# Kernel optimization log

Hardware: AMD Instinct MI355X
Metric: run time of the kernel (lower is better)

The kernel has to match this reference:

```python
"""Hybrid bidirectional encoder trunk (DEPTH layers) applied with the same weights to two request groups.

Each layer:
  h = RMSNorm_pre(x)
  one combined input projection of h -> columns for
     mixer A: global GQA with per-head RMS-normalised q/k and 2-D axial rotary over the token grid
     mixer B: windowed GQA (|t-s| <= 128) with a learned per-head sink logit, 1-D rotary
     mixer C: Hawk/Griffin recurrent branch: centred width-4 depthwise conv -> bidirectional RG-LRU,
              multiplied by a GeLU gate branch
     per-channel merge gates (one D_MODEL-wide sigmoid gate per branch)
  each branch -> its own D_MODEL-wide projection, gated sum, one output projection
  x = x + RMSNorm_post(mixer_out)
  x = x + RMSNorm_post2(SquaredReLU-MLP(RMSNorm_pre2(x)))

Inputs : x_prompt (BATCH, SEQ, D_MODEL), x_sample (DEC_BATCH, DEC_SEQ, D_MODEL), per-layer weights stacked on a
         leading DEPTH axis.
Outputs: (y_prompt (BATCH, SEQ, D_MODEL), y_sample (DEC_BATCH, DEC_SEQ, D_MODEL)).
"""
import jax, jax.numpy as jnp
from jax import lax

D_MODEL = 2048
BATCH = 4
SEQ = 8192
DEPTH = 4
DEC_BATCH = 2
DEC_SEQ = 8192

HEAD_DIM = 128
A_HEADS = 8
A_KV = 2
B_HEADS = 8
B_KV = 2
C_WIDTH = 1024
C_BLOCKS = 8
C_BLOCK_W = C_WIDTH // C_BLOCKS
CONV_W = 4
LRU_C = 8.0
MIX_W = 1024
N_BRANCH = 3
FF = 4 * D_MODEL
WINDOW = 128
Q_BLOCK = 128
GRID_W = 64
ROPE_THETA = 10000.0
EPS = 1e-6

SPLIT_SIZES = (A_HEADS * HEAD_DIM, A_KV * HEAD_DIM, A_KV * HEAD_DIM,
               B_HEADS * HEAD_DIM, B_KV * HEAD_DIM, B_KV * HEAD_DIM,
               C_WIDTH, C_WIDTH, N_BRANCH * D_MODEL)
IN_W = 1024 + 256 + 256 + 1024 + 256 + 256 + 1024 + 1024 + 3 * 2048


def _rms_norm(x, g):
    xf = x.astype(jnp.float32)
    y = xf * lax.rsqrt(jnp.mean(jnp.square(xf), axis=-1, keepdims=True) + EPS)
    return (y * g.astype(jnp.float32)).astype(x.dtype)


def _rope_angles_1d(s):
    t = jnp.arange(s, dtype=jnp.float32)
    inv = ROPE_THETA ** (-jnp.arange(0, HEAD_DIM, 2, dtype=jnp.float32) / HEAD_DIM)
    return t[:, None] * inv[None, :]


def _rope_angles_axial(s):
    rows = s // GRID_W
    row = jnp.repeat(jnp.arange(rows, dtype=jnp.float32), GRID_W)
    col = jnp.tile(jnp.arange(GRID_W, dtype=jnp.float32), rows)
    half = HEAD_DIM // 2
    inv = ROPE_THETA ** (-jnp.arange(0, half, 2, dtype=jnp.float32) / half)
    return jnp.concatenate([row[:, None] * inv[None, :], col[:, None] * inv[None, :]], axis=-1)


def _apply_rope(x, ang):
    cos = jnp.cos(ang)[None, :, None, :]
    sin = jnp.sin(ang)[None, :, None, :]
    x1, x2 = jnp.split(x.astype(jnp.float32), 2, axis=-1)
    return jnp.concatenate([x1 * cos - x2 * sin, x2 * cos + x1 * sin], axis=-1).astype(x.dtype)


def _global_attention(q, k, v):
    b, s, h, d = q.shape
    kvh = k.shape[2]
    g = h // kvh
    nb = s // Q_BLOCK
    scale = d ** -0.5
    qb = q.reshape(b, nb, Q_BLOCK, kvh, g, d).transpose(1, 0, 2, 3, 4, 5)

    def block(qi):
        sc = jnp.einsum('bqhgd,bkhd->bhgqk', qi, k, preferred_element_type=jnp.float32) * scale
        p = jax.nn.softmax(sc, axis=-1)
        return jnp.einsum('bhgqk,bkhd->bqhgd', p.astype(v.dtype), v)

    o = lax.map(block, qb)
    return o.transpose(1, 0, 2, 3, 4, 5).reshape(b, s, h * d)


def _window_attention(q, k, v, sink):
    b, s, h, d = q.shape
    kvh = k.shape[2]
    g = h // kvh
    nb = s // Q_BLOCK
    scale = d ** -0.5
    pad = ((0, 0), (Q_BLOCK, Q_BLOCK), (0, 0), (0, 0))
    kp = jnp.pad(k, pad)
    vp = jnp.pad(v, pad)

    def bands(t):
        return jnp.concatenate(
            [t[:, o * Q_BLOCK: o * Q_BLOCK + s].reshape(b, nb, Q_BLOCK, kvh, d) for o in range(3)], axis=2)

    kb = bands(kp)
    vb = bands(vp)
    qb = q.reshape(b, nb, Q_BLOCK, kvh, g, d)
    sc = jnp.einsum('bnqhgd,bnkhd->bnhgqk', qb, kb, preferred_element_type=jnp.float32) * scale
    blk = jnp.arange(nb)[:, None, None] * Q_BLOCK
    qpos = blk + jnp.arange(Q_BLOCK)[None, :, None]
    kpos = blk - Q_BLOCK + jnp.arange(3 * Q_BLOCK)[None, None, :]
    valid = (jnp.abs(qpos - kpos) <= WINDOW) & (kpos >= 0) & (kpos < s)
    sc = jnp.where(valid[None, :, None, None], sc, -jnp.inf)
    sk = sink.astype(jnp.float32).reshape(kvh, g)[None, None, :, :, None, None]
    m = jnp.maximum(jnp.max(sc, axis=-1, keepdims=True), sk)
    e = jnp.exp(sc - m)
    p = e / (jnp.sum(e, axis=-1, keepdims=True) + jnp.exp(sk - m))
    o = jnp.einsum('bnhgqk,bnkhd->bnqhgd', p.astype(v.dtype), vb)
    return o.reshape(b, s, h * d)


def _lru_combine(c1, c2):
    a1, b1 = c1
    a2, b2 = c2
    return a1 * a2, a2 * b1 + b2


def _rglru_branch(xc, yc, conv_w, conv_b, gate_r_w, gate_r_b, gate_i_w, gate_i_b, lru_lambda):
    b, s, c = xc.shape
    left = CONV_W // 2
    xp = jnp.pad(xc, ((0, 0), (left, CONV_W - 1 - left), (0, 0)))
    u = conv_b
    for j in range(CONV_W):
        u = u + xp[:, j:j + s] * conv_w[j]
    ub = u.reshape(b, s, C_BLOCKS, C_BLOCK_W)
    uf = u.astype(jnp.float32)

    def direction(dd, reverse):
        r = jax.nn.sigmoid((jnp.einsum('bsnc,nce->bsne', ub, gate_r_w[dd]).reshape(b, s, c)
                            + gate_r_b[dd]).astype(jnp.float32))
        i = jax.nn.sigmoid((jnp.einsum('bsnc,nce->bsne', ub, gate_i_w[dd]).reshape(b, s, c)
                            + gate_i_b[dd]).astype(jnp.float32))
        log_a = LRU_C * r * jax.nn.log_sigmoid(lru_lambda[dd].astype(jnp.float32))
        a = jnp.exp(log_a)
        drive = jnp.sqrt(-jnp.expm1(2.0 * log_a)) * (i * uf)
        _, hs = lax.associative_scan(_lru_combine, (a, drive), axis=1, reverse=reverse)
        return hs

    hsum = direction(0, False) + direction(1, True)
    return (hsum * jax.nn.gelu(yc.astype(jnp.float32), approximate=True)).astype(xc.dtype)


def _mixer(h, p):
    b, s, _ = h.shape
    proj = h @ p['w_in']
    parts = []
    off = 0
    for sz in SPLIT_SIZES:
        parts.append(proj[..., off:off + sz])
        off += sz
    qa, ka, va, qb, kb, vb, xc, yc, gates = parts

    ang_ax = _rope_angles_axial(s)
    qa = _apply_rope(_rms_norm(qa.reshape(b, s, A_HEADS, HEAD_DIM), p['q_norm_a']), ang_ax)
    ka = _apply_rope(_rms_norm(ka.reshape(b, s, A_KV, HEAD_DIM), p['k_norm_a']), ang_ax)
    oa = _global_attention(qa, ka, va.reshape(b, s, A_KV, HEAD_DIM))

    ang_1d = _rope_angles_1d(s)
    qb = _apply_rope(qb.reshape(b, s, B_HEADS, HEAD_DIM), ang_1d)
    kb = _apply_rope(kb.reshape(b, s, B_KV, HEAD_DIM), ang_1d)
    ob = _window_attention(qb, kb, vb.reshape(b, s, B_KV, HEAD_DIM), p['sink_b'])

    oc = _rglru_branch(xc, yc, p['conv_w'], p['conv_b'], p['gate_r_w'], p['gate_r_b'],
                       p['gate_i_w'], p['gate_i_b'], p['lru_lambda'])

    g = jax.nn.sigmoid(gates.astype(jnp.float32)).astype(h.dtype).reshape(b, s, N_BRANCH, D_MODEL)
    wb = p['w_branch']
    merged = (g[:, :, 0] * (oa @ wb[0]) + g[:, :, 1] * (ob @ wb[1]) + g[:, :, 2] * (oc @ wb[2]))
    return merged @ p['w_out']


def _mlp(h, w_in, w_out):
    return jnp.square(jax.nn.relu(h @ w_in)) @ w_out


def _trunk(x, layers):
    for p in layers:
        x = x + _rms_norm(_mixer(_rms_norm(x, p['norm_mix_pre']), p), p['norm_mix_post'])
        x = x + _rms_norm(_mlp(_rms_norm(x, p['norm_ffn_pre']), p['w_ffn_in'], p['w_ffn_out']),
                          p['norm_ffn_post'])
    return x


def setup_inputs(seed: int = 0) -> dict:
    key = jax.random.key(seed)
    ks = jax.random.split(key, 24)
    f32 = jnp.float32
    nrm = lambda k, shape, scale: jax.random.normal(k, shape, f32) * scale
    gain = lambda k, shape: 1.0 + 0.05 * jax.random.normal(k, shape, f32)
    a_c = jax.random.uniform(ks[14], (DEPTH, 2, C_WIDTH), f32, 0.9, 0.999)
    a0 = a_c ** (1.0 / LRU_C)
    lru_lambda = jnp.log(a0) - jnp.log1p(-a0)
    return {
        'x_prompt': jax.random.normal(ks[0], (BATCH, SEQ, D_MODEL), f32),
        'x_sample': jax.random.normal(ks[1], (DEC_BATCH, DEC_SEQ, D_MODEL), f32),
        'norm_mix_pre': gain(ks[2], (DEPTH, D_MODEL)),
        'norm_mix_post': gain(ks[3], (DEPTH, D_MODEL)),
        'norm_ffn_pre': gain(ks[4], (DEPTH, D_MODEL)),
        'norm_ffn_post': gain(ks[5], (DEPTH, D_MODEL)),
        'w_in': nrm(ks[6], (DEPTH, D_MODEL, IN_W), D_MODEL ** -0.5),
        'q_norm_a': gain(ks[7], (DEPTH, HEAD_DIM)),
        'k_norm_a': gain(ks[8], (DEPTH, HEAD_DIM)),
        'sink_b': nrm(ks[9], (DEPTH, B_HEADS), 0.5),
        'conv_w': nrm(ks[10], (DEPTH, CONV_W, C_WIDTH), CONV_W ** -0.5),
        'conv_b': nrm(ks[11], (DEPTH, C_WIDTH), 0.01),
        'gate_r_w': nrm(ks[12], (DEPTH, 2, C_BLOCKS, C_BLOCK_W, C_BLOCK_W), C_BLOCK_W ** -0.5),
        'gate_r_b': nrm(ks[13], (DEPTH, 2, C_WIDTH), 0.01),
        'gate_i_w': nrm(ks[15], (DEPTH, 2, C_BLOCKS, C_BLOCK_W, C_BLOCK_W), C_BLOCK_W ** -0.5),
        'gate_i_b': nrm(ks[16], (DEPTH, 2, C_WIDTH), 0.01),
        'lru_lambda': lru_lambda,
        'w_branch': nrm(ks[17], (DEPTH, N_BRANCH, MIX_W, D_MODEL), MIX_W ** -0.5),
        'w_out': nrm(ks[18], (DEPTH, D_MODEL, D_MODEL), D_MODEL ** -0.5),
        'w_ffn_in': nrm(ks[19], (DEPTH, D_MODEL, FF), D_MODEL ** -0.5),
        'w_ffn_out': nrm(ks[20], (DEPTH, FF, D_MODEL), FF ** -0.5),
    }


def reference(x_prompt, x_sample, norm_mix_pre, norm_mix_post, norm_ffn_pre, norm_ffn_post, w_in,
              q_norm_a, k_norm_a, sink_b, conv_w, conv_b, gate_r_w, gate_r_b, gate_i_w, gate_i_b,
              lru_lambda, w_branch, w_out, w_ffn_in, w_ffn_out):
    layers = [dict(norm_mix_pre=norm_mix_pre[l], norm_mix_post=norm_mix_post[l],
                   norm_ffn_pre=norm_ffn_pre[l], norm_ffn_post=norm_ffn_post[l],
                   w_in=w_in[l], q_norm_a=q_norm_a[l], k_norm_a=k_norm_a[l], sink_b=sink_b[l],
                   conv_w=conv_w[l], conv_b=conv_b[l], gate_r_w=gate_r_w[l], gate_r_b=gate_r_b[l],
                   gate_i_w=gate_i_w[l], gate_i_b=gate_i_b[l], lru_lambda=lru_lambda[l],
                   w_branch=w_branch[l], w_out=w_out[l], w_ffn_in=w_ffn_in[l], w_ffn_out=w_ffn_out[l])
              for l in range(DEPTH)]
    y_prompt = _trunk(x_prompt, layers)
    y_sample = _trunk(x_sample, layers)
    return (y_prompt, y_sample)
```

## Files before the change

kernel.hip:

```cpp
#include <hip/hip_runtime.h>
#include <cstdio>
#include <cstdint>

#ifndef PH_MASK
#define PH_MASK 0xFFF
#endif
#ifndef SUBMASK
#define SUBMASK 7
#endif
#ifndef SD_A
#define SD_A 2
#endif
#ifndef SD_B
#define SD_B 1
#endif
#ifndef DUP_MASK
#define DUP_MASK 0
#endif
#define NREP(i) (1 + ((DUP_MASK >> (i)) & 1))
#ifndef MK_SINGLE
#define MK_SINGLE 1
#endif

#define LAS __attribute__((address_space(3)))
#define GAS __attribute__((address_space(1)))
#define CAS __attribute__((address_space(4)))
typedef unsigned short bf16;
typedef short bf16x8 __attribute__((ext_vector_type(8)));
typedef short s16x4 __attribute__((ext_vector_type(4)));
typedef float f32x4 __attribute__((ext_vector_type(4)));
typedef float f32x2 __attribute__((ext_vector_type(2)));
typedef float f32x16 __attribute__((ext_vector_type(16)));
typedef unsigned u32x4 __attribute__((ext_vector_type(4)));
typedef unsigned u32x2 __attribute__((ext_vector_type(2)));

constexpr int DM = 2048, SEQ = 8192, NTOK = 49152, TC = 16384, NCHUNK = 3, DEPTH = 4;
constexpr int INW = 11264, PWD = 5120, GWD = 6144, FFD = 8192, MWD = 1024, HD = 128;
constexpr int QA_OFF = 0, KA_OFF = 1024, VA_OFF = 1280, QB_OFF = 1536, KB_OFF = 2560, VB_OFF = 2816, XC_OFF = 3072, YC_OFF = 4096;
constexpr int NPROMPT_TOK = 32768;
constexpr float EPS = 1e-6f;
constexpr int LC = 32, NTCH = SEQ / LC;

constexpr size_t MiB = 1u << 20;
constexpr size_t WS_CTL = 0, CTL_ZERO_BYTES = 1 * MiB;
constexpr size_t WS_WIN = 2 * MiB;
constexpr size_t WS_WBR = 46 * MiB;
constexpr size_t WS_WOUT = 58 * MiB;
constexpr size_t WS_W1 = 66 * MiB;
constexpr size_t WS_W2 = 98 * MiB;
constexpr size_t WS_WG = 130 * MiB;
constexpr size_t WS_SUM = 131 * MiB;
constexpr size_t WS_CAR = 139 * MiB;
constexpr size_t WS_BRS = 143 * MiB;
constexpr size_t WS_H = 727 * MiB;
constexpr size_t WS_P = 271 * MiB;
constexpr size_t WS_G = 431 * MiB;
constexpr size_t WS_O = 623 * MiB;
constexpr size_t WS_TAB1 = 719 * MiB;
constexpr size_t WS_TABA = 723 * MiB;
constexpr size_t WS_END = 919 * MiB;
constexpr int CW_BAR = 4096;

constexpr int LDS_BYTES = 147456;
constexpr int MISC_OFF = 143360;

__device__ __forceinline__ unsigned cvt_pk_bf16(float lo, float hi) { unsigned r; asm volatile("v_cvt_pk_bf16_f32 %0, %1, %2" : "=v"(r) : "v"(lo), "v"(hi)); return r; }
__device__ __forceinline__ float bf_lo(unsigned w) { return __uint_as_float(w << 16); }
__device__ __forceinline__ float bf_hi(unsigned w) { return __uint_as_float(w & 0xffff0000u); }
__device__ __forceinline__ float bf2f(bf16 b) { return __uint_as_float(((unsigned)b) << 16); }
__device__ __forceinline__ float fast_sigmoid(float v) { return __builtin_amdgcn_rcpf(1.0f + __builtin_amdgcn_exp2f(-1.4426950408889634f * v)); }
__device__ __forceinline__ float wave_sum(float v, int lane) {
#pragma unroll
    for (int o = 1; o < 64; o <<= 1) v += __int_as_float(__builtin_amdgcn_ds_bpermute((lane ^ o) << 2, __float_as_int(v)));
    return v;
}

__device__ const double ROPE_F1[64] = {
1.59154943091895346e-01, 1.37822502603982849e-01, 1.19349370211248862e-01, 1.03352296618434064e-01, 8.94994016088910133e-02, 7.75032887553740585e-02, 6.71150830052272551e-02, 5.81192674418762462e-02,
5.03292121044697269e-02, 4.35833029420947638e-02, 3.77415888468699103e-02, 3.26828760272190911e-02, 2.83022152813622411e-02, 2.45087241866802648e-02, 2.12237020815031856e-02, 1.83789966569160986e-02,
1.59154943091895339e-02, 1.37822502603982842e-02, 1.19349370211248869e-02, 1.03352296618434060e-02, 8.94994016088910202e-03, 7.75032887553740654e-03, 6.71150830052272551e-03, 5.81192674418762427e-03,
5.03292121044697286e-03, 4.35833029420947656e-03, 3.77415888468699086e-03, 3.26828760272190893e-03, 2.83022152813622403e-03, 2.45087241866802661e-03, 2.12237020815031847e-03, 1.83789966569160995e-03,
1.59154943091895335e-03, 1.37822502603982846e-03, 1.19349370211248865e-03, 1.03352296618434069e-03, 8.94994016088910115e-04, 7.75032887553740654e-04, 6.71150830052272508e-04, 5.81192674418762427e-04,
5.03292121044697243e-04, 4.35833029420947678e-04, 3.77415888468699086e-04, 3.26828760272190871e-04, 2.83022152813622381e-04, 2.45087241866802661e-04, 2.12237020815031847e-04, 1.83789966569160984e-04,
1.59154943091895346e-04, 1.37822502603982835e-04, 1.19349370211248871e-04, 1.03352296618434063e-04, 8.94994016088910088e-05, 7.75032887553740654e-05, 6.71150830052272508e-05, 5.81192674418762400e-05,
5.03292121044697243e-05, 4.35833029420947644e-05, 3.77415888468699120e-05, 3.26828760272190871e-05, 2.83022152813622381e-05, 2.45087241866802641e-05, 2.12237020815031861e-05, 1.83789966569160984e-05 };
__device__ const double ROPE_FA[32] = {
1.59154943091895346e-01, 1.19349370211248862e-01, 8.94994016088910133e-02, 6.71150830052272551e-02, 5.03292121044697269e-02, 3.77415888468699103e-02, 2.83022152813622411e-02, 2.12237020815031856e-02,
1.59154943091895339e-02, 1.19349370211248869e-02, 8.94994016088910202e-03, 6.71150830052272551e-03, 5.03292121044697286e-03, 3.77415888468699086e-03, 2.83022152813622403e-03, 2.12237020815031847e-03,
1.59154943091895335e-03, 1.19349370211248865e-03, 8.94994016088910115e-04, 6.71150830052272508e-04, 5.03292121044697243e-04, 3.77415888468699086e-04, 2.83022152813622381e-04, 2.12237020815031847e-04,
1.59154943091895346e-04, 1.19349370211248871e-04, 8.94994016088910088e-05, 6.71150830052272508e-05, 5.03292121044697243e-05, 3.77415888468699120e-05, 2.83022152813622381e-05, 2.12237020815031861e-05 };

namespace pg8 {
typedef unsigned short bf16_t;
constexpr int BM = 256, BK = 64, HALF = 128, HTB = HALF * BK * 2, STAGE_BYTES = 8 * HTB, NXCD = 8, WGM = 8;
// ... 496 lines not shown
    for (int j = 0; j < 8; ++j) { const f32x4 gg = gr[64 * j]; u32x2 w; w.x = cvt_pk_bf16(v[j].x * rstd * gg.x, v[j].y * rstd * gg.y); w.y = cvt_pk_bf16(v[j].z * rstd * gg.z, v[j].w * rstd * gg.w); o8[64 * j] = w; }
}
template <bool SECOND>
__device__ __forceinline__ void resid_norm_row(const float* yrow, const float* xold, float* xout, const float* g1, const float* g2, bf16* hrow, int lane) {
    const f32x4* yr = (const f32x4*)yrow + lane; const f32x4* xr = (const f32x4*)xold + lane; const f32x4* g1r = (const f32x4*)g1 + lane;
    f32x4 v[8]; float s = 0.f;
#pragma unroll
    for (int j = 0; j < 8; ++j) { v[j] = yr[64 * j]; s += (v[j].x * v[j].x + v[j].y * v[j].y) + (v[j].z * v[j].z + v[j].w * v[j].w); }
    const float rstd = 1.0f / sqrtf(wave_sum(s, lane) * (1.0f / DM) + EPS);
    float s2 = 0.f;
#pragma unroll
    for (int j = 0; j < 8; ++j) { const f32x4 gg = g1r[64 * j]; const f32x4 xo = xr[64 * j]; v[j] = xo + v[j] * rstd * gg; ((f32x4*)xout + lane)[64 * j] = v[j];
        s2 += (v[j].x * v[j].x + v[j].y * v[j].y) + (v[j].z * v[j].z + v[j].w * v[j].w); }
    if constexpr (SECOND) {
        const float rstd2 = 1.0f / sqrtf(wave_sum(s2, lane) * (1.0f / DM) + EPS);
        const f32x4* g2r = (const f32x4*)g2 + lane; u32x2* o8 = (u32x2*)hrow + lane;
#pragma unroll
        for (int j = 0; j < 8; ++j) { const f32x4 gg = g2r[64 * j]; u32x2 w; w.x = cvt_pk_bf16(v[j].x * rstd2 * gg.x, v[j].y * rstd2 * gg.y); w.y = cvt_pk_bf16(v[j].z * rstd2 * gg.z, v[j].w * rstd2 * gg.w); o8[64 * j] = w; }
    }
}

__device__ __forceinline__ void krope_token(bf16* prow, const f32x2* taba, const f32x2* tab1, const float* kn, int lane) {
    const f32x2 csa = taba[lane], cs1 = tab1[lane];
    const float kg1 = kn[lane], kg2 = kn[64 + lane];
#pragma unroll
    for (int h = 0; h < 2; ++h) {
        bf16* p = prow + KA_OFF + h * HD;
        const float x1 = bf2f(p[lane]), x2 = bf2f(p[64 + lane]);
        const float rstd = 1.0f / sqrtf(wave_sum(x1 * x1 + x2 * x2, lane) * (1.0f / HD) + EPS);
        const float y1 = x1 * rstd * kg1, y2 = x2 * rstd * kg2;
        const float o1 = y1 * csa.x - y2 * csa.y, o2 = y2 * csa.x + y1 * csa.y;
        p[lane] = (bf16)(cvt_pk_bf16(o1, o1) & 0xffffu); p[64 + lane] = (bf16)(cvt_pk_bf16(o2, o2) & 0xffffu);
    }
#pragma unroll
    for (int h = 0; h < 2; ++h) {
        bf16* p = prow + KB_OFF + h * HD;
        const float x1 = bf2f(p[lane]), x2 = bf2f(p[64 + lane]);
        const float o1 = x1 * cs1.x - x2 * cs1.y, o2 = x2 * cs1.x + x1 * cs1.y;
        p[lane] = (bf16)(cvt_pk_bf16(o1, o1) & 0xffffu); p[64 + lane] = (bf16)(cvt_pk_bf16(o2, o2) & 0xffffu);
    }
}
__device__ __forceinline__ void rope_tables(f32x2* tab1, f32x2* taba, int gtid, int nthr) {
    for (int i = gtid; i < SEQ * 64; i += nthr) {
        const int pos = i >> 6, j = i & 63;
        const double rev1 = (double)pos * ROPE_F1[j];
        const double reva = (double)(j < 32 ? (pos >> 6) : (pos & 63)) * ROPE_FA[j & 31];
        const float f1 = (float)(rev1 - __builtin_floor(rev1)), fa = (float)(reva - __builtin_floor(reva));
        tab1[i] = (f32x2){__builtin_amdgcn_cosf(f1), __builtin_amdgcn_sinf(f1)};
        taba[i] = (f32x2){__builtin_amdgcn_cosf(fa), __builtin_amdgcn_sinf(fa)};
    }
}

struct CParams { const float* conv_w; const float* conv_b; const float* gate_r_b; const float* gate_i_b; const float* lam; const bf16* WG; };
template <int PASS>
__device__ __forceinline__ void c_unit(LAS unsigned char* lds, const bf16* P, bf16* OC, const CParams& cp, f32x2* SUM, const float* CAR, int seq, int tc, int nb) {
    constexpr int UP = 136;
    LAS bf16* U = (LAS bf16*)lds;
    LAS float* AD = (LAS float*)(lds + 16384);
    int tid_ = threadIdx.x; asm volatile("" : "+v"(tid_));
    const int tid = tid_, wave = tid >> 6, lane = tid & 63;
    {
        const int t = tid >> 4, c8 = (tid & 15) * 8, cg = nb * 128 + c8, ts = tc * LC + t;
        float u8[8];
        { const f32x4 b0 = *(const f32x4*)(cp.conv_b + cg), b1 = *(const f32x4*)(cp.conv_b + cg + 4); u8[0] = b0.x; u8[1] = b0.y; u8[2] = b0.z; u8[3] = b0.w; u8[4] = b1.x; u8[5] = b1.y; u8[6] = b1.z; u8[7] = b1.w; }
#pragma unroll
        for (int j = 0; j < 4; ++j) { const int tt = ts - 2 + j;
            if (tt >= 0 && tt < SEQ) {
                const u32x4 xw = *(const u32x4*)(P + (size_t)(seq * SEQ + tt) * PWD + XC_OFF + cg);
                const f32x4 w0 = *(const f32x4*)(cp.conv_w + j * MWD + cg), w1 = *(const f32x4*)(cp.conv_w + j * MWD + cg + 4);
                u8[0] += bf_lo(xw.x) * w0.x; u8[1] += bf_hi(xw.x) * w0.y; u8[2] += bf_lo(xw.y) * w0.z; u8[3] += bf_hi(xw.y) * w0.w;
                u8[4] += bf_lo(xw.z) * w1.x; u8[5] += bf_hi(xw.z) * w1.y; u8[6] += bf_lo(xw.w) * w1.z; u8[7] += bf_hi(xw.w) * w1.w; } }
        u32x4 w; w.x = cvt_pk_bf16(u8[0], u8[1]); w.y = cvt_pk_bf16(u8[2], u8[3]); w.z = cvt_pk_bf16(u8[4], u8[5]); w.w = cvt_pk_bf16(u8[6], u8[7]);
        *(LAS u32x4*)(U + t * UP + c8) = w;
    }
    __syncthreads();
    {
        const int dd = wave >> 2, q = wave & 3, r = lane & 31, h = lane >> 5;
        const bf16* wrp = cp.WG + ((size_t)((dd * 2 + 0) * 8 + nb) * 128 + 32 * q + r) * 128 + 8 * h;
        const bf16* wip = cp.WG + ((size_t)((dd * 2 + 1) * 8 + nb) * 128 + 32 * q + r) * 128 + 8 * h;
        f32x16 accr = {}, acci = {};
#pragma unroll
        for (int ks = 0; ks < 8; ++ks) {
            const bf16x8 af = *(const LAS bf16x8*)(U + r * UP + 16 * ks + 8 * h);
            const bf16x8 br = *(const bf16x8*)(wrp + 16 * ks), bi = *(const bf16x8*)(wip + 16 * ks);
            accr = __builtin_amdgcn_mfma_f32_32x32x16_bf16(af, br, accr, 0, 0, 0);
            acci = __builtin_amdgcn_mfma_f32_32x32x16_bf16(af, bi, acci, 0, 0, 0);
        }
        const int ch = 32 * q + r, cg = nb * 128 + ch;
        const float rb = cp.gate_r_b[dd * MWD + cg], ib = cp.gate_i_b[dd * MWD + cg], lam = cp.lam[dd * MWD + cg];
        const float el = __builtin_amdgcn_exp2f(-1.4426950408889634f * lam);
        const float ls8 = -8.0f * (lam > 3.0f ? el * (1.0f - el * (0.5f - el * (1.0f / 3.0f))) : 0.6931471805599453f * __builtin_amdgcn_logf(1.0f + el));
        LAS float* pa = AD + (dd * 2 + 0) * (32 * 128) + ch; LAS float* pd = AD + (dd * 2 + 1) * (32 * 128) + ch;
#pragma unroll
        for (int reg = 0; reg < 16; ++reg) {
            const int tt = (reg & 3) + 8 * (reg >> 2) + 4 * h;
            const float rr = fast_sigmoid(accr[reg] + rb), ii = fast_sigmoid(acci[reg] + ib);
            const float la = ls8 * rr;
            const float av = __builtin_amdgcn_exp2f(1.4426950408889634f * la);
            const float x2 = 2.0f * la;
            const float om = fabsf(x2) < 0.25f ? -x2 * (1.0f + x2 * (0.5f + x2 * ((1.0f / 6.0f) + x2 * ((1.0f / 24.0f) + x2 * ((1.0f / 120.0f) + x2 * (1.0f / 720.0f)))))) : 1.0f - av * av;
            const float uf = bf2f(U[tt * UP + ch]);
            pa[tt * 128] = av; pd[tt * 128] = sqrtf(om) * (ii * uf);
        }
    }
    __syncthreads();
    if (tid < 256) {
        const int dd = tid >> 7, ch = tid & 127, cg = nb * 128 + ch;
        LAS float* pa = AD + (dd * 2 + 0) * (32 * 128) + ch; LAS float* pd = AD + (dd * 2 + 1) * (32 * 128) + ch;
        const size_t si = ((size_t)(seq * NTCH + tc) * 2 + dd) * MWD + cg;
        if constexpr (PASS == 1) {
            float hh = 0.f, pp = 1.f;
#pragma unroll 8
            for (int s = 0; s < LC; ++s) { const int t = dd ? LC - 1 - s : s; const float av = pa[t * 128], dv = pd[t * 128]; hh = av * hh + dv; pp *= av; }
            SUM[si] = (f32x2){pp, hh};
        } else {
            float hh = CAR[si];
#pragma unroll 8
            for (int s = 0; s < LC; ++s) { const int t = dd ? LC - 1 - s : s; const float av = pa[t * 128], dv = pd[t * 128]; hh = av * hh + dv; pa[t * 128] = hh; }
        }
    }
    if constexpr (PASS == 3) {
        __syncthreads();
        const int t = tid >> 4, c8 = (tid & 15) * 8, cg = nb * 128 + c8; const size_t row = (size_t)(seq * SEQ + tc * LC + t);
        const u32x4 yw = *(const u32x4*)(P + row * PWD + YC_OFF + cg);
        const float y[8] = {bf_lo(yw.x), bf_hi(yw.x), bf_lo(yw.y), bf_hi(yw.y), bf_lo(yw.z), bf_hi(yw.z), bf_lo(yw.w), bf_hi(yw.w)};
        const LAS float* hf = AD + t * 128 + c8; const LAS float* hb = AD + 2 * (32 * 128) + t * 128 + c8;
        float o[8];
#pragma unroll
        for (int j = 0; j < 8; ++j) { const float z = 0.7978845608028654f * (y[j] + 0.044715f * y[j] * y[j] * y[j]);
            const float ge = y[j] * fast_sigmoid(2.0f * z);
            o[j] = (hf[j] + hb[j]) * ge; }
        u32x4 w; w.x = cvt_pk_bf16(o[0], o[1]); w.y = cvt_pk_bf16(o[2], o[3]); w.z = cvt_pk_bf16(o[4], o[5]); w.w = cvt_pk_bf16(o[6], o[7]);
        *(u32x4*)(OC + row * MWD + cg) = w;
    }
    __syncthreads();
}

__device__ __forceinline__ void phase_c2(LAS unsigned char* lds, const f32x2* SUM, float* CAR, int G, int bx) {
    int tid_ = threadIdx.x; asm volatile("" : "+v"(tid_));
    const int tid = tid_, seg = tid >> 6, lane = tid & 63;
    LAS f32x2* SEG = (LAS f32x2*)lds;
    for (int lgi = bx; lgi < 64; lgi += G) {
        const int seq = lgi >> 5, dd = (lgi >> 4) & 1, cg = (lgi & 15) * 64 + lane;
        const long step = dd ? -(long)(2 * MWD) : (long)(2 * MWD);
        const int tc0 = dd ? NTCH - 1 - seg * 32 : seg * 32;
        const f32x2* sp = SUM + ((size_t)(seq * NTCH + tc0) * 2 + dd) * MWD + cg;
        float* cp = CAR + ((size_t)(seq * NTCH + tc0) * 2 + dd) * MWD + cg;
        float pp = 1.f, hh = 0.f;
#pragma unroll 8
        for (int k = 0; k < 32; ++k) { const f32x2 s = sp[k * step]; hh = s.x * hh + s.y; pp *= s.x; }
        SEG[seg * 64 + lane] = (f32x2){pp, hh};
        __syncthreads();
        float carry = 0.f;
        for (int sg = 0; sg < seg; ++sg) { const f32x2 v = SEG[sg * 64 + lane]; carry = v.x * carry + v.y; }
#pragma unroll 8
        for (int k = 0; k < 32; ++k) { const f32x2 s = sp[k * step]; cp[k * step] = carry; carry = s.x * carry + s.y; }
        __syncthreads();
    }
}

__global__ void __launch_bounds__(512, 2) mk_fwd(Args args) {
    extern __shared__ __attribute__((aligned(16))) unsigned char lds_raw[];
    LAS unsigned char* lds = (LAS unsigned char*)lds_raw;
    {
        volatile LAS unsigned* MISC = (volatile LAS unsigned*)(lds + MISC_OFF);
        for (int u = threadIdx.x; u < (LDS_BYTES - MISC_OFF) / 4; u += 512) MISC[u] = 0u;
        __syncthreads();
    }
#if MK_SINGLE
    XcdBarrier bar = xcd_barrier_post((unsigned*)(args.ws + WS_CTL) + CW_BAR, (volatile LAS unsigned*)(lds + MISC_OFF) + 8);
#define GRID_BAR() xcd_barrier(bar)
#else
#define GRID_BAR() do {} while (0)
#endif
    const int lo = args.lo, hi = args.hi;
    int step = 0;
#define RUN(k) (lo <= (k) && (k) < hi)
#define SEAM(k) do { if (RUN((k) + 1)) GRID_BAR(); } while (0)
#define PHASE_ENTER() int tid = threadIdx.x; asm volatile("" : "+v"(tid)); int bx = blockIdx.x; asm volatile("" : "+s"(bx)); int G = gridDim.x; asm volatile("" : "+s"(G)); const int NGW = G * 8; (void)NGW; \
    const int lane = tid & 63, wave = __builtin_amdgcn_readfirstlane(tid >> 6), gw = bx * 8 + wave; \
    const CAS Args* ap = (const CAS Args*)__builtin_amdgcn_kernarg_segment_ptr(); asm volatile("" : "+s"(ap)); \
    unsigned char* ws = ap->ws; float* out = ap->out; (void)lane; (void)gw; (void)out; \
    bf16* const P = (bf16*)(ws + WS_P); float* const Y = (float*)(ws + WS_P); bf16* const GT = (bf16*)(ws + WS_G); bf16* const O = (bf16*)(ws + WS_O); bf16* const HID = (bf16*)(ws + WS_G); \
    (void)P; (void)Y; (void)GT; (void)O; (void)HID

    for (int l = 0; l < DEPTH; ++l) {
        { const int k = step++; if (RUN(k) && ((PH_MASK >> 0) & 1)) { PHASE_ENTER(); for (int rep_ = 0; rep_ < NREP(0); ++rep_) phase_weights(ap, ws, l, lds, gw, NGW, wave, lane);
            if (l == 0) {
                rope_tables((f32x2*)(ws + WS_TAB1), (f32x2*)(ws + WS_TABA), bx * 512 + tid, G * 512);
                const float* g = ap->in[2];
                for (int row = gw; row < NTOK; row += NGW) norm_row_to_bf16(x_in_row(ap->in[0], ap->in[1], row), g, (bf16*)(ws + WS_H) + (size_t)row * DM, lane); }
            SEAM(k); } }
        for (int c = 0; c < NCHUNK; ++c) {
            const int row0 = c * TC;
            #define HC ((bf16*)(ws + WS_H) + (size_t)c * TC * DM)
            { const int k = step++; if (RUN(k) && ((PH_MASK >> 2) & 1)) { PHASE_ENTER();
                pg8::Gemm g{HC, (bf16*)(ws + WS_WIN), DM}; pg8::StaticOrder S; S.init(TC, INW, G, bx); pg8::EpiIn E{P, GT};
                for (int rep_ = 0; rep_ < NREP(2); ++rep_) pg8::gemm_phase<pg8::EpiIn, pg8::StaticOrder>(lds, g, S, E);
                SEAM(k); } }
            { const int k = step++; if (RUN(k) && ((PH_MASK >> 3) & 1)) { PHASE_ENTER();
                const float* kn = ap->in[8] + (size_t)l * HD;
                for (int m = gw; m < TC; m += NGW) { const int pos = m & (SEQ - 1); krope_token(P + (size_t)m * PWD, (const f32x2*)(ws + WS_TABA) + pos * 64, (const f32x2*)(ws + WS_TAB1) + pos * 64, kn, lane); }
                CParams cp{ap->in[10] + (size_t)l * 4 * MWD, ap->in[11] + (size_t)l * MWD, ap->in[13] + (size_t)l * 2 * MWD, ap->in[15] + (size_t)l * 2 * MWD, ap->in[16] + (size_t)l * 2 * MWD, (bf16*)(ws + WS_WG)};
                for (int rep_ = 0; rep_ < NREP(3); ++rep_) for (int u = bx; u < 2 * NTCH * 8; u += G) { const int nb = u & 7, tc = (u >> 3) & (NTCH - 1), seq = u >> 11; c_unit<1>(lds, P, nullptr, cp, (f32x2*)(ws + WS_SUM), (float*)(ws + WS_CAR), seq, tc, nb); }
                SEAM(k); } }
            { const int k = step++; if (RUN(k) && ((PH_MASK >> 4) & 1)) { PHASE_ENTER(); for (int rep_ = 0; rep_ < NREP(4); ++rep_) phase_c2(lds, (f32x2*)(ws + WS_SUM), (float*)(ws + WS_CAR), G, bx); SEAM(k); } }
            { const int k = step++; if (RUN(k) && ((PH_MASK >> 5) & 1)) {
                if (SUBMASK & 1) { PHASE_ENTER(); const int xcd = bx & 7, rank = bx >> 3, nrank = G >> 3; for (int rep_ = 0; rep_ < NREP(12); ++rep_) for (int i = rank; i < 64; i += nrank) {
                    const int seq = xcd >> 2, kvh = (xcd >> 1) & 1, head = kvh * 4 + (xcd & 1) * 2 + (i >> 5), qb = i & 31;
                    const bf16* Qb = P + (size_t)(seq * SEQ + qb * 256) * PWD + QA_OFF + head * HD;
                    const bf16* Kh = P + (size_t)(seq * SEQ) * PWD + KA_OFF + kvh * HD; const bf16* Vh = P + (size_t)(seq * SEQ) * PWD + VA_OFF + kvh * HD;
                    att::attn_unit<0, SD_A>(Qb, Kh, Vh, O + (size_t)(seq * SEQ + qb * 256) * MWD + head * HD, SEQ / 64, 0, 0.f, (char*)lds_raw, (const f32x2*)(ws + WS_TABA) + qb * 256 * 64, ap->in[7] + (size_t)l * HD);
                } }
                if (SUBMASK & 2) { PHASE_ENTER(); const int xcd = bx & 7, rank = bx >> 3, nrank = G >> 3; for (int rep_ = 0; rep_ < NREP(13); ++rep_) for (int i = rank; i < 64; i += nrank) {
                    const int seq = xcd >> 2, kvh = (xcd >> 1) & 1, head = kvh * 4 + (xcd & 1) * 2 + (i >> 5), qb = i & 31;
                    const int k0 = (qb == 0) ? 0 : qb * 256 - 128, k1 = (qb == 31) ? SEQ : qb * 256 + 384;
                    const bf16* Qb = P + (size_t)(seq * SEQ + qb * 256) * PWD + QB_OFF + head * HD;
                    const bf16* Kh = P + (size_t)(seq * SEQ + k0) * PWD + KB_OFF + kvh * HD; const bf16* Vh = P + (size_t)(seq * SEQ + k0) * PWD + VB_OFF + kvh * HD;
                    att::attn_unit<1, SD_B>(Qb, Kh, Vh, O + (size_t)TC * MWD + (size_t)(seq * SEQ + qb * 256) * MWD + head * HD, (k1 - k0) / 64, qb * 256 - k0, ap->in[9][l * 8 + head], (char*)lds_raw, (const f32x2*)(ws + WS_TAB1) + qb * 256 * 64, nullptr);
                } }
                if (SUBMASK & 4) { PHASE_ENTER();
                CParams cp{ap->in[10] + (size_t)l * 4 * MWD, ap->in[11] + (size_t)l * MWD, ap->in[13] + (size_t)l * 2 * MWD, ap->in[15] + (size_t)l * 2 * MWD, ap->in[16] + (size_t)l * 2 * MWD, (bf16*)(ws + WS_WG)};
                for (int rep_ = 0; rep_ < NREP(14); ++rep_) for (int u = bx; u < 2 * NTCH * 8; u += G) { const int nb = u & 7, tc = (u >> 3) & (NTCH - 1), seq = u >> 11; c_unit<3>(lds, P, O + (size_t)2 * TC * MWD, cp, (f32x2*)(ws + WS_SUM), (float*)(ws + WS_CAR), seq, tc, nb); } }
                SEAM(k); } }
            { const int k = step++; if (RUN(k) && ((PH_MASK >> 6) & 1)) { PHASE_ENTER();
                pg8::Gemm g{O, (bf16*)(ws + WS_WBR), MWD}; pg8::BranchOrder S; S.base.init(TC, DM, G, bx); S.npanel = TC / 256;
                pg8::EpiBr E{GT, HC, (float*)(ws + WS_BRS) + (size_t)bx * 65536};
                for (int rep_ = 0; rep_ < NREP(6); ++rep_) pg8::gemm_phase<pg8::EpiBr, pg8::BranchOrder>(lds, g, S, E);
                SEAM(k); } }
            { const int k = step++; if (RUN(k) && ((PH_MASK >> 7) & 1)) { PHASE_ENTER();
                pg8::Gemm g{HC, (bf16*)(ws + WS_WOUT), DM}; pg8::StaticOrder S; S.init(TC, DM, G, bx); pg8::EpiF32 E{Y, DM};
                for (int rep_ = 0; rep_ < NREP(7); ++rep_) pg8::gemm_phase<pg8::EpiF32, pg8::StaticOrder>(lds, g, S, E);
                SEAM(k); } }
            { const int k = step++; if (RUN(k) && ((PH_MASK >> 8) & 1)) { PHASE_ENTER();
                const float* g1 = ap->in[3] + (size_t)l * DM; const float* g2 = ap->in[4] + (size_t)l * DM;
                for (int m = gw; m < TC; m += NGW) { const int row = row0 + m; const float* xo = (l == 0) ? x_in_row(ap->in[0], ap->in[1], row) : out + (size_t)row * DM;
                    resid_norm_row<true>(Y + (size_t)m * DM, xo, out + (size_t)row * DM, g1, g2, HC + (size_t)m * DM, lane); }
                SEAM(k); } }
            { const int k = step++; if (RUN(k) && ((PH_MASK >> 9) & 1)) { PHASE_ENTER();
                pg8::Gemm g{HC, (bf16*)(ws + WS_W1), DM}; pg8::StaticOrder S; S.init(TC, FFD, G, bx); pg8::EpiRelu2 E{HID, FFD};
                for (int rep_ = 0; rep_ < NREP(9); ++rep_) pg8::gemm_phase<pg8::EpiRelu2, pg8::StaticOrder>(lds, g, S, E);
                SEAM(k); } }
            { const int k = step++; if (RUN(k) && ((PH_MASK >> 10) & 1)) { PHASE_ENTER();
                pg8::Gemm g{HID, (bf16*)(ws + WS_W2), FFD}; pg8::StaticOrder S; S.init(TC, DM, G, bx); pg8::EpiF32 E{Y, DM};
                for (int rep_ = 0; rep_ < NREP(10); ++rep_) pg8::gemm_phase<pg8::EpiF32, pg8::StaticOrder>(lds, g, S, E);
                SEAM(k); } }
            { const int k = step++; if (RUN(k) && ((PH_MASK >> 11) & 1)) { PHASE_ENTER();
                const float* g1 = ap->in[5] + (size_t)l * DM;
                if (l + 1 < DEPTH) { const float* g2 = ap->in[2] + (size_t)(l + 1) * DM;
                    for (int m = gw; m < TC; m += NGW) { const int row = row0 + m; resid_norm_row<true>(Y + (size_t)m * DM, out + (size_t)row * DM, out + (size_t)row * DM, g1, g2, HC + (size_t)m * DM, lane); } }
                else { for (int m = gw; m < TC; m += NGW) { const int row = row0 + m; resid_norm_row<false>(Y + (size_t)m * DM, out + (size_t)row * DM, out + (size_t)row * DM, g1, nullptr, nullptr, lane); } }
                SEAM(k); } }
        }
    }
#undef RUN
#undef SEAM
}
constexpr int NSTEPS = DEPTH * (1 + NCHUNK * 10);

extern "C" void kernel_launch(void* const* d_in, const int* in_sizes, int n_in, void* d_out, int out_size, void* d_ws, size_t ws_size, hipStream_t stream) {
    static int grid = 0;
    if (grid == 0) {
        if (n_in != 21 || out_size != NTOK * DM || ws_size < WS_END) { fprintf(stderr, "kernel_launch: unexpected shapes (n_in %d out %d ws %zu)\n", n_in, out_size, ws_size); grid = -1; return; }
        int dev = 0, cus = 0, per_cu = 0;
        if (hipGetDevice(&dev) != hipSuccess || hipDeviceGetAttribute(&cus, hipDeviceAttributeMultiprocessorCount, dev) != hipSuccess) { grid = -1; return; }
        if (hipFuncSetAttribute((const void*)mk_fwd, hipFuncAttributeMaxDynamicSharedMemorySize, LDS_BYTES) != hipSuccess) { fprintf(stderr, "kernel_launch: hipFuncSetAttribute failed\n"); grid = -1; return; }
        if (hipOccupancyMaxActiveBlocksPerMultiprocessor(&per_cu, (const void*)mk_fwd, 512, LDS_BYTES) != hipSuccess || per_cu < 1) { fprintf(stderr, "kernel_launch: occupancy query says %d\n", per_cu); }
        (void)hipGetLastError();
        grid = cus;
    }
    if (grid < 0) return;
    if (hipMemsetAsync((char*)d_ws + WS_CTL, 0, CTL_ZERO_BYTES, stream) != hipSuccess) return;
    Args a{};
    for (int i = 0; i < 21; ++i) a.in[i] = (const float*)d_in[i];
    a.out = (float*)d_out; a.ws = (unsigned char*)d_ws;
#if MK_SINGLE
    a.lo = 0; a.hi = NSTEPS;
    hipLaunchKernelGGL(mk_fwd, dim3(grid), dim3(512), LDS_BYTES, stream, a);
#else
    for (int s = 0; s < NSTEPS; ++s) { a.lo = s; a.hi = s + 1; hipLaunchKernelGGL(mk_fwd, dim3(grid), dim3(512), LDS_BYTES, stream, a); }
#endif
    const hipError_t le = hipPeekAtLastError();
    if (le != hipSuccess) fprintf(stderr, "kernel_launch: launch failed: %s\n", hipGetErrorName(le));
}
```

Measured before the change: 36.26 ms.

## Replace chunked RG-LRU scan with 512-step sweeps and drop carry phase

The recurrent branch's per-32-token work units are replaced by sweeps over 512-token spans. Each sweep keeps the gate weights in registers, stages the conv weights in LDS, and prefetches the next 64-token tile of inputs while computing the current one. The separate carry-propagation phase (and its grid-wide barrier) is removed. Pass 3 now recomputes each span's incoming carry by serially folding the earlier span summaries, and it accumulates the backward direction into the output written by the forward direction. The cost is less parallelism (far fewer work units, each a long serial chain), extra redundant carry folding, and a second read-modify-write of the output for the backward direction.

```diff
diff --git a/kernel.hip b/kernel.hip
--- a/kernel.hip
+++ b/kernel.hip
@@ -39,7 +39,6 @@
 constexpr int QA_OFF = 0, KA_OFF = 1024, VA_OFF = 1280, QB_OFF = 1536, KB_OFF = 2560, VB_OFF = 2816, XC_OFF = 3072, YC_OFF = 4096;
 constexpr int NPROMPT_TOK = 32768;
 constexpr float EPS = 1e-6f;
-constexpr int LC = 32, NTCH = SEQ / LC;
 
 constexpr size_t MiB = 1u << 20;
 constexpr size_t WS_CTL = 0, CTL_ZERO_BYTES = 1 * MiB;
@@ -642,111 +641,110 @@
 }
 
 struct CParams { const float* conv_w; const float* conv_b; const float* gate_r_b; const float* gate_i_b; const float* lam; const bf16* WG; };
-template <int PASS>
-__device__ __forceinline__ void c_unit(LAS unsigned char* lds, const bf16* P, bf16* OC, const CParams& cp, f32x2* SUM, const float* CAR, int seq, int tc, int nb) {
+constexpr int CSPAN = 512, NSPAN = SEQ / CSPAN;
+template <int PASS, int DIR>
+__device__ __forceinline__ void c_sweep(LAS unsigned char* lds, const bf16* P, bf16* OC, const CParams& cp, f32x2* SUM, int seq, int nb, int sp) {
     constexpr int UP = 136;
     LAS bf16* U = (LAS bf16*)lds;
-    LAS float* AD = (LAS float*)(lds + 16384);
+    LAS float* AD = (LAS float*)(lds + 32768);
     int tid_ = threadIdx.x; asm volatile("" : "+v"(tid_));
     const int tid = tid_, wave = tid >> 6, lane = tid & 63;
-    {
-        const int t = tid >> 4, c8 = (tid & 15) * 8, cg = nb * 128 + c8, ts = tc * LC + t;
-        float u8[8];
-        { const f32x4 b0 = *(const f32x4*)(cp.conv_b + cg), b1 = *(const f32x4*)(cp.conv_b + cg + 4); u8[0] = b0.x; u8[1] = b0.y; u8[2] = b0.z; u8[3] = b0.w; u8[4] = b1.x; u8[5] = b1.y; u8[6] = b1.z; u8[7] = b1.w; }
-#pragma unroll
-        for (int j = 0; j < 4; ++j) { const int tt = ts - 2 + j;
-            if (tt >= 0 && tt < SEQ) {
-                const u32x4 xw = *(const u32x4*)(P + (size_t)(seq * SEQ + tt) * PWD + XC_OFF + cg);
-                const f32x4 w0 = *(const f32x4*)(cp.conv_w + j * MWD + cg), w1 = *(const f32x4*)(cp.conv_w + j * MWD + cg + 4);
-                u8[0] += bf_lo(xw.x) * w0.x; u8[1] += bf_hi(xw.x) * w0.y; u8[2] += bf_lo(xw.y) * w0.z; u8[3] += bf_hi(xw.y) * w0.w;
-                u8[4] += bf_lo(xw.z) * w1.x; u8[5] += bf_hi(xw.z) * w1.y; u8[6] += bf_lo(xw.w) * w1.z; u8[7] += bf_hi(xw.w) * w1.w; } }
-        u32x4 w; w.x = cvt_pk_bf16(u8[0], u8[1]); w.y = cvt_pk_bf16(u8[2], u8[3]); w.z = cvt_pk_bf16(u8[4], u8[5]); w.w = cvt_pk_bf16(u8[6], u8[7]);
-        *(LAS u32x4*)(U + t * UP + c8) = w;
-    }
+    const int t0 = tid >> 4, c8 = (tid & 15) * 8, cg8 = nb * 128 + c8;
+    LAS float* CW = (LAS float*)(lds + 32768 + 65536);
+    for (int i = tid; i < 5 * 128; i += 512) CW[i] = (i < 512) ? cp.conv_w[(i >> 7) * MWD + nb * 128 + (i & 127)] : cp.conv_b[nb * 128 + (i & 127)];
+    const int q = wave & 3, th = wave >> 2, r = lane & 31, h = lane >> 5;
+    bf16x8 bfr[8], bfi[8];
+    { const bf16* wrp = cp.WG + ((size_t)((DIR * 2 + 0) * 8 + nb) * 128 + 32 * q + r) * 128 + 8 * h;
+      const bf16* wip = cp.WG + ((size_t)((DIR * 2 + 1) * 8 + nb) * 128 + 32 * q + r) * 128 + 8 * h;
+#pragma unroll
+      for (int ks = 0; ks < 8; ++ks) { bfr[ks] = *(const bf16x8*)(wrp + 16 * ks); bfi[ks] = *(const bf16x8*)(wip + 16 * ks); } }
+    const int ch = 32 * q + r, cg = nb * 128 + ch;
+    const float rb = cp.gate_r_b[DIR * MWD + cg], ib = cp.gate_i_b[DIR * MWD + cg], lam = cp.lam[DIR * MWD + cg];
+    const float el = __builtin_amdgcn_exp2f(-1.4426950408889634f * lam);
+    const float ls8 = -8.0f * (lam > 3.0f ? el * (1.0f - el * (0.5f - el * (1.0f / 3.0f))) : 0.6931471805599453f * __builtin_amdgcn_logf(1.0f + el));
+    float hh = 0.f, pp = 1.f;
+    if constexpr (PASS == 3) {
+        if (tid < 128) {
+            const f32x2* sb = SUM + ((size_t)(seq * NSPAN) * 2 + DIR) * MWD + nb * 128 + tid;
+            if constexpr (DIR == 0) { for (int s = 0; s < sp; ++s) { const f32x2 v = sb[(size_t)s * 2 * MWD]; hh = v.x * hh + v.y; } }
+            else { for (int s = NSPAN - 1; s > sp; --s) { const f32x2 v = sb[(size_t)s * 2 * MWD]; hh = v.x * hh + v.y; } }
+        }
+    }
+    const size_t rowbase = (size_t)seq * SEQ + (size_t)sp * CSPAN;
+    const int posbase = sp * CSPAN;
+    u32x4 xw[2][4];
+#define C_LOADX(tile) do { _Pragma("unroll") for (int hf = 0; hf < 2; ++hf) _Pragma("unroll") for (int j = 0; j < 4; ++j) { const int tt = posbase + (tile) * 64 + t0 + 32 * hf - 2 + j; \
+        xw[hf][j] = (tt >= 0 && tt < SEQ) ? *(const u32x4*)(P + ((size_t)seq * SEQ + tt) * PWD + XC_OFF + cg8) : (u32x4){0u, 0u, 0u, 0u}; } } while (0)
+    C_LOADX(DIR ? 7 : 0);
     __syncthreads();
-    {
-        const int dd = wave >> 2, q = wave & 3, r = lane & 31, h = lane >> 5;
-        const bf16* wrp = cp.WG + ((size_t)((dd * 2 + 0) * 8 + nb) * 128 + 32 * q + r) * 128 + 8 * h;
-        const bf16* wip = cp.WG + ((size_t)((dd * 2 + 1) * 8 + nb) * 128 + 32 * q + r) * 128 + 8 * h;
-        f32x16 accr = {}, acci = {};
-#pragma unroll
-        for (int ks = 0; ks < 8; ++ks) {
-            const bf16x8 af = *(const LAS bf16x8*)(U + r * UP + 16 * ks + 8 * h);
-            const bf16x8 br = *(const bf16x8*)(wrp + 16 * ks), bi = *(const bf16x8*)(wip + 16 * ks);
-            accr = __builtin_amdgcn_mfma_f32_32x32x16_bf16(af, br, accr, 0, 0, 0);
-            acci = __builtin_amdgcn_mfma_f32_32x32x16_bf16(af, bi, acci, 0, 0, 0);
+    for (int it = 0; it < 8; ++it) {
+        const int tile = DIR ? 7 - it : it;
+#pragma unroll
+        for (int hf = 0; hf < 2; ++hf) {
+            float u8[8];
+            { const f32x4 b0 = *(const LAS f32x4*)(CW + 512 + c8), b1 = *(const LAS f32x4*)(CW + 512 + c8 + 4); u8[0] = b0.x; u8[1] = b0.y; u8[2] = b0.z; u8[3] = b0.w; u8[4] = b1.x; u8[5] = b1.y; u8[6] = b1.z; u8[7] = b1.w; }
+#pragma unroll
+            for (int j = 0; j < 4; ++j) { const u32x4 x = xw[hf][j]; const f32x4 w0 = *(const LAS f32x4*)(CW + j * 128 + c8), w1 = *(const LAS f32x4*)(CW + j * 128 + c8 + 4);
+                u8[0] += bf_lo(x.x) * w0.x; u8[1] += bf_hi(x.x) * w0.y; u8[2] += bf_lo(x.y) * w0.z; u8[3] += bf_hi(x.y) * w0.w;
+                u8[4] += bf_lo(x.z) * w1.x; u8[5] += bf_hi(x.z) * w1.y; u8[6] += bf_lo(x.w) * w1.z; u8[7] += bf_hi(x.w) * w1.w; }
+            u32x4 w; w.x = cvt_pk_bf16(u8[0], u8[1]); w.y = cvt_pk_bf16(u8[2], u8[3]); w.z = cvt_pk_bf16(u8[4], u8[5]); w.w = cvt_pk_bf16(u8[6], u8[7]);
+            *(LAS u32x4*)(U + (t0 + 32 * hf) * UP + c8) = w;
         }
-        const int ch = 32 * q + r, cg = nb * 128 + ch;
-        const float rb = cp.gate_r_b[dd * MWD + cg], ib = cp.gate_i_b[dd * MWD + cg], lam = cp.lam[dd * MWD + cg];
-        const float el = __builtin_amdgcn_exp2f(-1.4426950408889634f * lam);
-        const float ls8 = -8.0f * (lam > 3.0f ? el * (1.0f - el * (0.5f - el * (1.0f / 3.0f))) : 0.6931471805599453f * __builtin_amdgcn_logf(1.0f + el));
-        LAS float* pa = AD + (dd * 2 + 0) * (32 * 128) + ch; LAS float* pd = AD + (dd * 2 + 1) * (32 * 128) + ch;
-#pragma unroll
-        for (int reg = 0; reg < 16; ++reg) {
-            const int tt = (reg & 3) + 8 * (reg >> 2) + 4 * h;
-            const float rr = fast_sigmoid(accr[reg] + rb), ii = fast_sigmoid(acci[reg] + ib);
-            const float la = ls8 * rr;
-            const float av = __builtin_amdgcn_exp2f(1.4426950408889634f * la);
-            const float x2 = 2.0f * la;
-            const float om = fabsf(x2) < 0.25f ? -x2 * (1.0f + x2 * (0.5f + x2 * ((1.0f / 6.0f) + x2 * ((1.0f / 24.0f) + x2 * ((1.0f / 120.0f) + x2 * (1.0f / 720.0f)))))) : 1.0f - av * av;
-            const float uf = bf2f(U[tt * UP + ch]);
-            pa[tt * 128] = av; pd[tt * 128] = sqrtf(om) * (ii * uf);
+        if (it < 7) C_LOADX(DIR ? 6 - it : it + 1);
+        __syncthreads();
+        {
+            f32x16 accr = {}, acci = {};
+#pragma unroll
+            for (int ks = 0; ks < 8; ++ks) {
+                const bf16x8 af = *(const LAS bf16x8*)(U + (32 * th + r) * UP + 16 * ks + 8 * h);
+                accr = __builtin_amdgcn_mfma_f32_32x32x16_bf16(af, bfr[ks], accr, 0, 0, 0);
+                acci = __builtin_amdgcn_mfma_f32_32x32x16_bf16(af, bfi[ks], acci, 0, 0, 0);
+            }
+            LAS float* pa = AD + ch; LAS float* pd = AD + 64 * 128 + ch;
+#pragma unroll
+            for (int reg = 0; reg < 16; ++reg) {
+                const int tt = 32 * th + (reg & 3) + 8 * (reg >> 2) + 4 * h;
+                const float rr = fast_sigmoid(accr[reg] + rb), ii = fast_sigmoid(acci[reg] + ib);
+                const float la = ls8 * rr;
+                const float av = __builtin_amdgcn_exp2f(1.4426950408889634f * la);
+                const float x2 = 2.0f * la;
+                const float om = fabsf(x2) < 0.25f ? -x2 * (1.0f + x2 * (0.5f + x2 * ((1.0f / 6.0f) + x2 * ((1.0f / 24.0f) + x2 * ((1.0f / 120.0f) + x2 * (1.0f / 720.0f)))))) : 1.0f - av * av;
+                const float uf = bf2f(U[tt * UP + ch]);
+                pa[tt * 128] = av; pd[tt * 128] = sqrtf(om) * (ii * uf);
+            }
         }
-    }
+        u32x4 yw[2], ow[2];
+        if constexpr (PASS == 3) {
+#pragma unroll
+            for (int hf = 0; hf < 2; ++hf) { const size_t row = rowbase + tile * 64 + t0 + 32 * hf; yw[hf] = *(const u32x4*)(P + row * PWD + YC_OFF + cg8);
+                if constexpr (DIR == 1) ow[hf] = *(const u32x4*)(OC + row * MWD + cg8); }
+        }
+        __syncthreads();
+        if (tid < 128) {
+            LAS float* pa = AD + tid; LAS float* pd = AD + 64 * 128 + tid;
+#pragma unroll 16
+            for (int s = 0; s < 64; ++s) { const int t = DIR ? 63 - s : s; const float av = pa[t * 128], dv = pd[t * 128]; hh = av * hh + dv;
+                if constexpr (PASS == 1) pp *= av; else pa[t * 128] = hh; }
+        }
+        if constexpr (PASS == 3) {
+            __syncthreads();
+#pragma unroll
+            for (int hf = 0; hf < 2; ++hf) { const int t = t0 + 32 * hf; const size_t row = rowbase + tile * 64 + t;
+                const u32x4 y4 = yw[hf];
+                const float y[8] = {bf_lo(y4.x), bf_hi(y4.x), bf_lo(y4.y), bf_hi(y4.y), bf_lo(y4.z), bf_hi(y4.z), bf_lo(y4.w), bf_hi(y4.w)};
+                const LAS float* hp = AD + t * 128 + c8;
+                float o[8];
+#pragma unroll
+                for (int j = 0; j < 8; ++j) { const float z = 0.7978845608028654f * (y[j] + 0.044715f * y[j] * y[j] * y[j]);
+                    o[j] = hp[j] * (y[j] * fast_sigmoid(2.0f * z)); }
+                if constexpr (DIR == 1) { const u32x4 p4 = ow[hf]; o[0] += bf_lo(p4.x); o[1] += bf_hi(p4.x); o[2] += bf_lo(p4.y); o[3] += bf_hi(p4.y); o[4] += bf_lo(p4.z); o[5] += bf_hi(p4.z); o[6] += bf_lo(p4.w); o[7] += bf_hi(p4.w); }
+                u32x4 w; w.x = cvt_pk_bf16(o[0], o[1]); w.y = cvt_pk_bf16(o[2], o[3]); w.z = cvt_pk_bf16(o[4], o[5]); w.w = cvt_pk_bf16(o[6], o[7]);
+                *(u32x4*)(OC + row * MWD + cg8) = w; }
+        }
+    }
+#undef C_LOADX
+    if constexpr (PASS == 1) { if (tid < 128) SUM[((size_t)(seq * NSPAN + sp) * 2 + DIR) * MWD + nb * 128 + tid] = (f32x2){pp, hh}; }
     __syncthreads();
-    if (tid < 256) {
-        const int dd = tid >> 7, ch = tid & 127, cg = nb * 128 + ch;
-        LAS float* pa = AD + (dd * 2 + 0) * (32 * 128) + ch; LAS float* pd = AD + (dd * 2 + 1) * (32 * 128) + ch;
-        const size_t si = ((size_t)(seq * NTCH + tc) * 2 + dd) * MWD + cg;
-        if constexpr (PASS == 1) {
-            float hh = 0.f, pp = 1.f;
-#pragma unroll 8
-            for (int s = 0; s < LC; ++s) { const int t = dd ? LC - 1 - s : s; const float av = pa[t * 128], dv = pd[t * 128]; hh = av * hh + dv; pp *= av; }
-            SUM[si] = (f32x2){pp, hh};
-        } else {
-            float hh = CAR[si];
-#pragma unroll 8
-            for (int s = 0; s < LC; ++s) { const int t = dd ? LC - 1 - s : s; const float av = pa[t * 128], dv = pd[t * 128]; hh = av * hh + dv; pa[t * 128] = hh; }
-        }
-    }
-    if constexpr (PASS == 3) {
-        __syncthreads();
-        const int t = tid >> 4, c8 = (tid & 15) * 8, cg = nb * 128 + c8; const size_t row = (size_t)(seq * SEQ + tc * LC + t);
-        const u32x4 yw = *(const u32x4*)(P + row * PWD + YC_OFF + cg);
-        const float y[8] = {bf_lo(yw.x), bf_hi(yw.x), bf_lo(yw.y), bf_hi(yw.y), bf_lo(yw.z), bf_hi(yw.z), bf_lo(yw.w), bf_hi(yw.w)};
-        const LAS float* hf = AD + t * 128 + c8; const LAS float* hb = AD + 2 * (32 * 128) + t * 128 + c8;
-        float o[8];
-#pragma unroll
-        for (int j = 0; j < 8; ++j) { const float z = 0.7978845608028654f * (y[j] + 0.044715f * y[j] * y[j] * y[j]);
-            const float ge = y[j] * fast_sigmoid(2.0f * z);
-            o[j] = (hf[j] + hb[j]) * ge; }
-        u32x4 w; w.x = cvt_pk_bf16(o[0], o[1]); w.y = cvt_pk_bf16(o[2], o[3]); w.z = cvt_pk_bf16(o[4], o[5]); w.w = cvt_pk_bf16(o[6], o[7]);
-        *(u32x4*)(OC + row * MWD + cg) = w;
-    }
-    __syncthreads();
-}
-
-__device__ __forceinline__ void phase_c2(LAS unsigned char* lds, const f32x2* SUM, float* CAR, int G, int bx) {
-    int tid_ = threadIdx.x; asm volatile("" : "+v"(tid_));
-    const int tid = tid_, seg = tid >> 6, lane = tid & 63;
-    LAS f32x2* SEG = (LAS f32x2*)lds;
-    for (int lgi = bx; lgi < 64; lgi += G) {
-        const int seq = lgi >> 5, dd = (lgi >> 4) & 1, cg = (lgi & 15) * 64 + lane;
-        const long step = dd ? -(long)(2 * MWD) : (long)(2 * MWD);
-        const int tc0 = dd ? NTCH - 1 - seg * 32 : seg * 32;
-        const f32x2* sp = SUM + ((size_t)(seq * NTCH + tc0) * 2 + dd) * MWD + cg;
-        float* cp = CAR + ((size_t)(seq * NTCH + tc0) * 2 + dd) * MWD + cg;
-        float pp = 1.f, hh = 0.f;
-#pragma unroll 8
-        for (int k = 0; k < 32; ++k) { const f32x2 s = sp[k * step]; hh = s.x * hh + s.y; pp *= s.x; }
-        SEG[seg * 64 + lane] = (f32x2){pp, hh};
-        __syncthreads();
-        float carry = 0.f;
-        for (int sg = 0; sg < seg; ++sg) { const f32x2 v = SEG[sg * 64 + lane]; carry = v.x * carry + v.y; }
-#pragma unroll 8
-        for (int k = 0; k < 32; ++k) { const f32x2 s = sp[k * step]; cp[k * step] = carry; carry = s.x * carry + s.y; }
-        __syncthreads();
-    }
 }
 
 __global__ void __launch_bounds__(512, 2) mk_fwd(Args args) {
@@ -792,9 +790,9 @@
                 const float* kn = ap->in[8] + (size_t)l * HD;
                 for (int m = gw; m < TC; m += NGW) { const int pos = m & (SEQ - 1); krope_token(P + (size_t)m * PWD, (const f32x2*)(ws + WS_TABA) + pos * 64, (const f32x2*)(ws + WS_TAB1) + pos * 64, kn, lane); }
                 CParams cp{ap->in[10] + (size_t)l * 4 * MWD, ap->in[11] + (size_t)l * MWD, ap->in[13] + (size_t)l * 2 * MWD, ap->in[15] + (size_t)l * 2 * MWD, ap->in[16] + (size_t)l * 2 * MWD, (bf16*)(ws + WS_WG)};
-                for (int rep_ = 0; rep_ < NREP(3); ++rep_) for (int u = bx; u < 2 * NTCH * 8; u += G) { const int nb = u & 7, tc = (u >> 3) & (NTCH - 1), seq = u >> 11; c_unit<1>(lds, P, nullptr, cp, (f32x2*)(ws + WS_SUM), (float*)(ws + WS_CAR), seq, tc, nb); }
+                for (int rep_ = 0; rep_ < NREP(3); ++rep_) for (int u = bx; u < 2 * 8 * NSPAN; u += G) { const int sp = u & (NSPAN - 1), nb = (u >> 4) & 7, seq = u >> 7;
+                    c_sweep<1, 0>(lds, P, nullptr, cp, (f32x2*)(ws + WS_SUM), seq, nb, sp); c_sweep<1, 1>(lds, P, nullptr, cp, (f32x2*)(ws + WS_SUM), seq, nb, sp); }
                 SEAM(k); } }
-            { const int k = step++; if (RUN(k) && ((PH_MASK >> 4) & 1)) { PHASE_ENTER(); for (int rep_ = 0; rep_ < NREP(4); ++rep_) phase_c2(lds, (f32x2*)(ws + WS_SUM), (float*)(ws + WS_CAR), G, bx); SEAM(k); } }
             { const int k = step++; if (RUN(k) && ((PH_MASK >> 5) & 1)) {
                 if (SUBMASK & 1) { PHASE_ENTER(); const int xcd = bx & 7, rank = bx >> 3, nrank = G >> 3; for (int rep_ = 0; rep_ < NREP(12); ++rep_) for (int i = rank; i < 64; i += nrank) {
                     const int seq = xcd >> 2, kvh = (xcd >> 1) & 1, head = kvh * 4 + (xcd & 1) * 2 + (i >> 5), qb = i & 31;
@@ -811,7 +809,8 @@
                 } }
                 if (SUBMASK & 4) { PHASE_ENTER();
                 CParams cp{ap->in[10] + (size_t)l * 4 * MWD, ap->in[11] + (size_t)l * MWD, ap->in[13] + (size_t)l * 2 * MWD, ap->in[15] + (size_t)l * 2 * MWD, ap->in[16] + (size_t)l * 2 * MWD, (bf16*)(ws + WS_WG)};
-                for (int rep_ = 0; rep_ < NREP(14); ++rep_) for (int u = bx; u < 2 * NTCH * 8; u += G) { const int nb = u & 7, tc = (u >> 3) & (NTCH - 1), seq = u >> 11; c_unit<3>(lds, P, O + (size_t)2 * TC * MWD, cp, (f32x2*)(ws + WS_SUM), (float*)(ws + WS_CAR), seq, tc, nb); } }
+                for (int rep_ = 0; rep_ < NREP(14); ++rep_) for (int u = bx; u < 2 * 8 * NSPAN; u += G) { const int sp = u & (NSPAN - 1), nb = (u >> 4) & 7, seq = u >> 7;
+                    c_sweep<3, 0>(lds, P, O + (size_t)2 * TC * MWD, cp, (f32x2*)(ws + WS_SUM), seq, nb, sp); c_sweep<3, 1>(lds, P, O + (size_t)2 * TC * MWD, cp, (f32x2*)(ws + WS_SUM), seq, nb, sp); } }
                 SEAM(k); } }
             { const int k = step++; if (RUN(k) && ((PH_MASK >> 6) & 1)) { PHASE_ENTER();
                 pg8::Gemm g{O, (bf16*)(ws + WS_WBR), MWD}; pg8::BranchOrder S; S.base.init(TC, DM, G, bx); S.npanel = TC / 256;
@@ -846,7 +845,7 @@
 #undef RUN
 #undef SEAM
 }
-constexpr int NSTEPS = DEPTH * (1 + NCHUNK * 10);
+constexpr int NSTEPS = DEPTH * (1 + NCHUNK * 9);
 
 extern "C" void kernel_launch(void* const* d_in, const int* in_sizes, int n_in, void* d_out, int out_size, void* d_ws, size_t ws_size, hipStream_t stream) {
     static int grid = 0;
```

Result: faster. 35.05 ms (-3.3%).
